# Performance work log

Measured on AMD Instinct MI355X. Metric: run time of the kernel, lower is better.

The kernel has to match this reference:

```python
"""Two post-norm (DeepNorm) hybrid layers of a flow-matching backbone over latent tokens.

Inputs:
  x      (BATCH, SEQ, D_MODEL)      noisy latent tokens, flattened grid t -> (t // GRID_W, t % GRID_W)
  c      (BATCH, D_MODEL)           per-sample conditioning vector (timestep + pooled condition)
  ctx    (BATCH, CTX_LEN, D_MODEL)  context tokens, an un-noised prefix passing through the same layers
  c_ctx  (D_MODEL,)                 learned constant conditioning vector used for the context tokens
  per-layer parameters stacked on a leading DEPTH axis.
Output:
  (BATCH, SEQ, D_MODEL) latent stream after DEPTH layers.

Each layer: adaLN modulation -> one combined input projection whose columns are split among three
parallel head groups (multi-head latent attention, differential attention, chunked spatial-gating MLP)
-> concatenation -> one output projection -> gated DeepNorm post-LayerNorm residual -> gated MLP with a
centred depthwise convolution -> gated DeepNorm post-LayerNorm residual.
Latent queries attend in one softmax over all context keys plus all latent keys; context queries attend to
context keys only. Context tokens carry no position; latent tokens use 2-D axial rotary positions.
"""
import math
import jax
import jax.numpy as jnp
from jax import lax

D_MODEL = 1024
BATCH = 2
SEQ = 8192
DEPTH = 2

CTX_LEN = 256
GRID_W = 64
D_MIX = D_MODEL
MLA_HEADS = 4
MLA_W = D_MIX // 2
MLA_DV = MLA_W // MLA_HEADS
MLA_NOPE = 128
MLA_ROPE = 64
Q_LORA = 384
KV_LORA = 256
DIFF_HEADS = 4
DIFF_W = D_MIX // 4
DIFF_DV = DIFF_W // DIFF_HEADS
DIFF_DQK = DIFF_DV // 2
CHUNK_W = D_MIX - MLA_W - DIFF_W
CHUNK_GROUPS = 4
CHUNK_GW = CHUNK_W // CHUNK_GROUPS
CHUNK = 128
D_FF = 2816
CONV_W = 3
Q_BLOCK = 128
ROPE_BASE = 10000.0
EPS = 1e-6
DN_ALPHA = (2 * DEPTH) ** 0.25
DN_BETA = (8 * DEPTH) ** -0.25
MLA_SCALE = (MLA_NOPE + MLA_ROPE) ** -0.5
DIFF_SCALE = DIFF_DQK ** -0.5
IN_SPLITS = [Q_LORA,
             Q_LORA + KV_LORA,
             Q_LORA + KV_LORA + MLA_ROPE,
             Q_LORA + KV_LORA + MLA_ROPE + DIFF_W,
             Q_LORA + KV_LORA + MLA_ROPE + 2 * DIFF_W,
             Q_LORA + KV_LORA + MLA_ROPE + 3 * DIFF_W]
IN_W = Q_LORA + KV_LORA + MLA_ROPE + 3 * DIFF_W + 2 * CHUNK_W


PARAM_NAMES = ["ada_w", "ada_b", "w_in", "mla_gq", "mla_wuq", "mla_gkv", "mla_wukv",
               "diff_lq1", "diff_lk1", "diff_lq2", "diff_lk2", "diff_subln_g",
               "sgu_ln_g", "sgu_ln_b", "sgu_ws", "sgu_bs", "w_o", "ln1_g", "ln1_b",
               "ffn_wup", "ffn_convw", "ffn_convb", "ffn_wdown", "ln2_g", "ln2_b"]


def layer_norm(x, g, b):
    xf = x.astype(jnp.float32)
    mu = jnp.mean(xf, -1, keepdims=True)
    var = jnp.mean(jnp.square(xf - mu), -1, keepdims=True)
    return ((xf - mu) * lax.rsqrt(var + EPS)).astype(x.dtype) * g + b


def rms_norm(x, g):
    xf = x.astype(jnp.float32)
    return (xf * lax.rsqrt(jnp.mean(xf * xf, -1, keepdims=True) + EPS)).astype(x.dtype) * g


def rope_1d(x, pos):
    n = x.shape[-1] // 2
    inv = ROPE_BASE ** (-jnp.arange(n, dtype=jnp.float32) / n)
    ang = pos.astype(jnp.float32)[:, None] * inv[None, :]
    cos = jnp.cos(ang)[None, :, None, :].astype(x.dtype)
    sin = jnp.sin(ang)[None, :, None, :].astype(x.dtype)
    x1, x2 = x[..., :n], x[..., n:]
    return jnp.concatenate([x1 * cos - x2 * sin, x2 * cos + x1 * sin], -1)


def axial_rope(x, rows, cols):
    half = x.shape[-1] // 2
    return jnp.concatenate([rope_1d(x[..., :half], rows), rope_1d(x[..., half:], cols)], -1)


def attention(q, k, v, scale):
    B, Sq, H, Dk = q.shape
    Dv = v.shape[-1]
    nblk = Sq // Q_BLOCK
    qb = jnp.moveaxis(q.reshape(B, nblk, Q_BLOCK, H, Dk), 1, 0)

    def one_block(qblk):
        s = jnp.einsum('bqhd,bkhd->bhqk', qblk, k).astype(jnp.float32) * scale
        p = jax.nn.softmax(s, axis=-1).astype(v.dtype)
        return jnp.einsum('bhqk,bkhd->bqhd', p, v)

    o = lax.map(one_block, qb)
    return jnp.moveaxis(o, 0, 1).reshape(B, Sq, H, Dv)


def project_stream(z, p, rows, cols):
    B, S, _ = z.shape
    if rows is None:
        rot = lambda t: t
    else:
        rot = lambda t: axial_rope(t, rows, cols)
    q_lat, kv_lat, k_r, dq, dk, dv, zch = jnp.split(z, IN_SPLITS, axis=-1)
    qm = (rms_norm(q_lat, p["mla_gq"]) @ p["mla_wuq"]).reshape(B, S, MLA_HEADS, MLA_NOPE + MLA_ROPE)
    qm = jnp.concatenate([qm[..., :MLA_NOPE], rot(qm[..., MLA_NOPE:])], -1)
    kvm = (rms_norm(kv_lat, p["mla_gkv"]) @ p["mla_wukv"]).reshape(B, S, MLA_HEADS, MLA_NOPE + MLA_DV)
    kr = rot(k_r[:, :, None, :])
    km = jnp.concatenate([kvm[..., :MLA_NOPE], jnp.broadcast_to(kr, (B, S, MLA_HEADS, MLA_ROPE))], -1)
    vm = kvm[..., MLA_NOPE:]

    def two_maps(t):
        t = t.reshape(B, S, DIFF_HEADS, 2, DIFF_DQK)
        return rot(jnp.swapaxes(t, 2, 3).reshape(B, S, 2 * DIFF_HEADS, DIFF_DQK))

    qd = two_maps(dq)
    kd = two_maps(dk)
    vd = jnp.tile(dv.reshape(B, S, DIFF_HEADS, DIFF_DV), (1, 1, 2, 1))
    return qm, km, vm, qd, kd, vd, zch


def chunk_mix(z, p):
    z = jax.nn.gelu(z)
    u, v = jnp.split(z, 2, axis=-1)
    v = layer_norm(v, p["sgu_ln_g"], p["sgu_ln_b"])
    B, S, _ = v.shape
    vg = v.reshape(B, S // CHUNK, CHUNK, CHUNK_GROUPS, CHUNK_GW)
    mixed = jnp.einsum('gpq,bnqgc->bnpgc', p["sgu_ws"], vg) + p["sgu_bs"].T[None, None, :, :, None]
    return u * mixed.reshape(B, S, CHUNK_W)


def mixer(h, hc, rows, cols, p, layer_idx, need_ctx):
    qm, km, vm, qd, kd, vd, zch = project_stream(h @ p["w_in"], p, rows, cols)
    qmc, kmc, vmc, qdc, kdc, vdc, zchc = project_stream(hc @ p["w_in"], p, None, None)
    lam_init = 0.8 - 0.6 * math.exp(-0.3 * layer_idx)
    lam = (jnp.exp(jnp.sum(p["diff_lq1"] * p["diff_lk1"]))
           - jnp.exp(jnp.sum(p["diff_lq2"] * p["diff_lk2"])) + lam_init)

    def merge(o_m, o_d, z_c):
        Bn, Sn = o_m.shape[:2]
        d = o_d[:, :, :DIFF_HEADS] - lam * o_d[:, :, DIFF_HEADS:]
        d = rms_norm(d, p["diff_subln_g"]) * (1.0 - lam_init)
        y = jnp.concatenate([o_m.reshape(Bn, Sn, MLA_W), d.reshape(Bn, Sn, DIFF_W), chunk_mix(z_c, p)], -1)
        return y @ p["w_o"]

    o_m = attention(qm, jnp.concatenate([kmc, km], 1), jnp.concatenate([vmc, vm], 1), MLA_SCALE)
    o_d = attention(qd, jnp.concatenate([kdc, kd], 1), jnp.concatenate([vdc, vd], 1), DIFF_SCALE)
    y = merge(o_m, o_d, zch)
    yc = None
    if need_ctx:
        yc = merge(attention(qmc, kmc, vmc, MLA_SCALE), attention(qdc, kdc, vdc, DIFF_SCALE), zchc)
    return y, yc


def dwconv3(h, w, b):
    hp = jnp.pad(h, ((0, 0), (1, 1), (0, 0)))
    return hp[:, :-2] * w[0] + hp[:, 1:-1] * w[1] + hp[:, 2:] * w[2] + b


def conv_ffn(h, p):
    u = dwconv3(h @ p["ffn_wup"], p["ffn_convw"], p["ffn_convb"])
    gate, val = jnp.split(u, 2, axis=-1)
    return (jax.nn.silu(gate) * val) @ p["ffn_wdown"]


def layer(x, xc, mod, modc, rows, cols, p, layer_idx, need_ctx):
    sh1, sc1, g1, sh2, sc2, g2 = jnp.split(mod, 6, axis=-1)
    csh1, csc1, cg1, csh2, csc2, cg2 = jnp.split(modc, 6, axis=-1)
    y, yc = mixer(x * (1.0 + sc1) + sh1, xc * (1.0 + csc1) + csh1, rows, cols, p, layer_idx, need_ctx)
    x = layer_norm(DN_ALPHA * x + g1 * y, p["ln1_g"], p["ln1_b"])
    x = layer_norm(DN_ALPHA * x + g2 * conv_ffn(x * (1.0 + sc2) + sh2, p), p["ln2_g"], p["ln2_b"])
    if need_ctx:
        xc = layer_norm(DN_ALPHA * xc + cg1 * yc, p["ln1_g"], p["ln1_b"])
        xc = layer_norm(DN_ALPHA * xc + cg2 * conv_ffn(xc * (1.0 + csc2) + csh2, p), p["ln2_g"], p["ln2_b"])
    return x, xc


def setup_inputs(seed: int = 0) -> dict:
    key = jax.random.key(seed)
    ks = iter(jax.random.split(key, 40))
    f32 = jnp.float32
    nrm = lambda shape, s: jax.random.normal(next(ks), shape, f32) * s
    gain = lambda shape: 1.0 + nrm(shape, 0.02)
    L = DEPTH
    return {
        "x": nrm((BATCH, SEQ, D_MODEL), 1.0),
        "c": nrm((BATCH, D_MODEL), 1.0),
        "ctx": nrm((BATCH, CTX_LEN, D_MODEL), 1.0),
        "c_ctx": nrm((D_MODEL,), 1.0),
        "ada_w": nrm((L, D_MODEL, 6 * D_MODEL), 0.5 * D_MODEL ** -0.5),
        "ada_b": nrm((L, 6 * D_MODEL), 0.02),
        "w_in": nrm((L, D_MODEL, IN_W), D_MODEL ** -0.5),
        "mla_gq": gain((L, Q_LORA)),
        "mla_wuq": nrm((L, Q_LORA, MLA_HEADS * (MLA_NOPE + MLA_ROPE)), Q_LORA ** -0.5),
        "mla_gkv": gain((L, KV_LORA)),
        "mla_wukv": nrm((L, KV_LORA, MLA_HEADS * (MLA_NOPE + MLA_DV)), KV_LORA ** -0.5),
        "diff_lq1": nrm((L, DIFF_DQK), 0.1),
        "diff_lk1": nrm((L, DIFF_DQK), 0.1),
        "diff_lq2": nrm((L, DIFF_DQK), 0.1),
        "diff_lk2": nrm((L, DIFF_DQK), 0.1),
        "diff_subln_g": gain((L, DIFF_DV)),
        "sgu_ln_g": gain((L, CHUNK_W)),
        "sgu_ln_b": nrm((L, CHUNK_W), 0.02),
        "sgu_ws": nrm((L, CHUNK_GROUPS, CHUNK, CHUNK), CHUNK ** -0.5),
        "sgu_bs": gain((L, CHUNK_GROUPS, CHUNK)),
        "w_o": nrm((L, D_MIX, D_MODEL), DN_BETA * D_MIX ** -0.5),
        "ln1_g": gain((L, D_MODEL)),
        "ln1_b": nrm((L, D_MODEL), 0.02),
        "ffn_wup": nrm((L, D_MODEL, 2 * D_FF), D_MODEL ** -0.5),
        "ffn_convw": nrm((L, CONV_W, 2 * D_FF), CONV_W ** -0.5),
        "ffn_convb": nrm((L, 2 * D_FF), 0.01),
        "ffn_wdown": nrm((L, D_FF, D_MODEL), DN_BETA * D_FF ** -0.5),
        "ln2_g": gain((L, D_MODEL)),
        "ln2_b": nrm((L, D_MODEL), 0.02),
    }


def reference(x, c, ctx, c_ctx, ada_w, ada_b, w_in, mla_gq, mla_wuq, mla_gkv, mla_wukv,
              diff_lq1, diff_lk1, diff_lq2, diff_lk2, diff_subln_g, sgu_ln_g, sgu_ln_b, sgu_ws, sgu_bs,
              w_o, ln1_g, ln1_b, ffn_wup, ffn_convw, ffn_convb, ffn_wdown, ln2_g, ln2_b):
    S = x.shape[1]
    ROWS = S // GRID_W
    rows = jnp.repeat(jnp.arange(ROWS, dtype=jnp.int32), GRID_W)
    cols = jnp.tile(jnp.arange(GRID_W, dtype=jnp.int32), ROWS)
    stacked = [ada_w, ada_b, w_in, mla_gq, mla_wuq, mla_gkv, mla_wukv,
               diff_lq1, diff_lk1, diff_lq2, diff_lk2, diff_subln_g,
               sgu_ln_g, sgu_ln_b, sgu_ws, sgu_bs, w_o, ln1_g, ln1_b,
               ffn_wup, ffn_convw, ffn_convb, ffn_wdown, ln2_g, ln2_b]
    s_c = jax.nn.silu(c)
    s_cc = jax.nn.silu(c_ctx)
    xc = ctx
    for l in range(DEPTH):
        p = {name: arr[l] for name, arr in zip(PARAM_NAMES, stacked)}
        mod = (s_c @ p["ada_w"] + p["ada_b"])[:, None, :]
        modc = (s_cc @ p["ada_w"] + p["ada_b"])[None, None, :]
        x, xc = layer(x, xc, mod, modc, rows, cols, p, l, l < DEPTH - 1)
    return x
```

## Files before the change

kernel.hip:

```cpp
#include <hip/hip_runtime.h>
#include <hip/hip_cooperative_groups.h>
#include <stdint.h>
#include <cstdio>
namespace cg = cooperative_groups;

typedef unsigned short bf16_t;
typedef short bf16x8 __attribute__((ext_vector_type(8)));
typedef float f32x16 __attribute__((ext_vector_type(16)));
typedef float f32x4 __attribute__((ext_vector_type(4)));
typedef float f32x2 __attribute__((ext_vector_type(2)));
typedef unsigned u32x4 __attribute__((ext_vector_type(4)));
typedef unsigned u32x2 __attribute__((ext_vector_type(2)));

constexpr int DM = 1024, NBATCH = 2, SEQ = 8192, CTX = 256, SB = SEQ + CTX  , T = NBATCH * SB  ;
constexpr int INW = 1984, DFF = 2816, NLAYER = 2;
constexpr int KP = 1088;
constexpr float EPS = 1e-6f;
constexpr float DN_ALPHA = 1.4142135623730951f;
constexpr float LOG2E = 1.4426950408889634f;
constexpr float QS_MLA = 0.07216878364870322f * LOG2E;
constexpr float QS_DIFF = 0.17677669529663687f * LOG2E;

constexpr size_t al256(size_t x) { return (x + 255) / 256 * 256; }
constexpr size_t W_IN = 0;
// ... 248 lines not shown
#pragma unroll
          for (int r = 0; r < 16; ++r) ut[(64 * wm + 32 * mb + crow(r, hi)) * 128 + 32 * nb + l31] = acc[mb][nb][r];
    }
    __syncthreads();
    post(h);
  }
  __syncthreads();
}

struct RowId { int r0; __device__ __forceinline__ int operator()(int i) const { return r0 + i; } };
struct RowHalo { int r0; __device__ __forceinline__ int operator()(int i) const { int r = r0 + i; r = r < 0 ? 0 : r; return r > T - 1 ? T - 1 : r; } };

__device__ __forceinline__ void transpose_item(const float* __restrict__ src, int ldsrc, int K  , bf16_t* __restrict__ dst, int kt, int ntile, int mode,
                               const float* __restrict__ kscale, float* tile) {
  const int tid = get_tid(), k0 = kt * 64, n0 = ntile * 64;
#pragma unroll
  for (int i = 0; i < 2; ++i) {
    const int kk = (tid >> 4) + 32 * i, n4 = (tid & 15) * 4, nn = n0 + n4;
    const int sc = mode == 1 ? (((nn & 63) < 32) ? (nn >> 6) * 32 + (nn & 31) : DFF + (nn >> 6) * 32 + (nn & 31)) : nn;
    f32x4 v = *(const f32x4*)(src + (size_t)(k0 + kk) * ldsrc + sc);
    if (kscale) { const float g = kscale[k0 + kk]; v *= g; }
    float* tp = tile + kk * 65 + n4; tp[0] = v[0]; tp[1] = v[1]; tp[2] = v[2]; tp[3] = v[3];
  }
  __syncthreads();
  {
    const int n = tid >> 3, kc = tid & 7; const float* tp = tile + (kc * 8) * 65 + n;
    u32x4 w; w[0] = cvtpk(tp[0], tp[65]); w[1] = cvtpk(tp[130], tp[195]); w[2] = cvtpk(tp[260], tp[325]); w[3] = cvtpk(tp[390], tp[455]);
    *(u32x4*)(dst + (size_t)(n0 + n) * K + k0 + kc * 8) = w;
  }
  __syncthreads();
}

__device__ __forceinline__ void phase0(PP pp, char* lds) {
  const int tid = get_tid();
  float* svec = (float*)lds; float* red = (float*)(lds + 12288); float* tile = (float*)(lds + 20480);
  for (int i = tid; i < 3072; i += 512) { const int v = i >> 10, k = i & 1023; const float val = v < 2 ? pp->c[v * 1024 + k] : pp->c_ctx[k]; svec[i] = silu_f(val); }
  __syncthreads();
  constexpr int N_ADA = 192, N_ROPE = 1, N_TR = 3000, N_SG = 16, PER_L = N_TR + N_SG;
  constexpr int N_ITEMS = N_ADA + N_ROPE + NLAYER * PER_L;
  for (int it = get_bid(); it < N_ITEMS; it += gridDim.x) {
    if (it < N_ADA) {
      const int l = it / 96, c0 = (it % 96) * 64, col = tid & 63, kg = tid >> 6;
      const float* wp = pp->ada_w + ((size_t)l * 1024 + kg * 128) * 6144 + c0 + col;
      float a0 = 0.f, a1 = 0.f, a2 = 0.f;
#pragma unroll 8
      for (int k = 0; k < 128; ++k) { const float w = wp[(size_t)k * 6144]; const int kk = kg * 128 + k; a0 += svec[kk] * w; a1 += svec[1024 + kk] * w; a2 += svec[2048 + kk] * w; }
      red[(kg * 3 + 0) * 64 + col] = a0; red[(kg * 3 + 1) * 64 + col] = a1; red[(kg * 3 + 2) * 64 + col] = a2;
      __syncthreads();
      if (tid < 192) { const int v = tid >> 6; float s = 0.f;
#pragma unroll
        for (int g = 0; g < 8; ++g) s += red[(g * 3 + v) * 64 + col];
        ((float*)(pp->ws + OFF_MOD))[(size_t)(l * 3 + v) * 6144 + c0 + col] = s + pp->ada_b[l * 6144 + c0 + col]; }
      __syncthreads();
    } else if (it < N_ADA + N_ROPE) {
      for (int e = tid; e < 128 * 24; e += 512) {
        const int pos = e / 24, i = e % 24; const bool big = i < 16; const int ii = big ? i : i - 16;
        const float inv = exp2f(-(float)ii / (big ? 16.f : 8.f) * 13.287712379549449f);
        const float ang = (float)pos * inv;
        const double a = (double)ang; const double n = rint(a * 0.15915494309189535); const float y = (float)(a - n * 6.283185307179586);
        f32x2 cs; cs[0] = cosf(y); cs[1] = sinf(y);
        if (big) ((f32x2*)(pp->ws + OFF_CS16))[pos * 16 + ii] = cs; else ((f32x2*)(pp->ws + OFF_CS8))[pos * 8 + ii] = cs;
      }
    } else {
      const int q = it - N_ADA - N_ROPE, l = q / PER_L; int t = q % PER_L;
      bf16_t* wl = (bf16_t*)(pp->ws + OFF_W) + (size_t)l * W_LAYER;
      if (t < 496) transpose_item(pp->w_in + (size_t)l * 1024 * INW, INW, KP, wl + W_IN, t % 16, t / 16, 0, nullptr, tile);
      else if (t < 568) { t -= 496; transpose_item(pp->mla_wuq + (size_t)l * 384 * 768, 768, 384, wl + W_UQ, t % 6, t / 6, 0, pp->mla_gq + l * 384, tile); }
      else if (t < 632) { t -= 568; transpose_item(pp->mla_wukv + (size_t)l * 256 * 1024, 1024, 256, wl + W_UKV, t % 4, t / 4, 0, pp->mla_gkv + l * 256, tile); }
      else if (t < 888) { t -= 632; transpose_item(pp->w_o + (size_t)l * 1024 * 1024, 1024, KP, wl + W_O, t % 16, t / 16, 0, nullptr, tile); }
      else if (t < 2296) { t -= 888; transpose_item(pp->ffn_wup + (size_t)l * 1024 * 5632, 5632, KP, wl + W_UP, t % 16, t / 16, 1, nullptr, tile); }
      else if (t < 3000) { t -= 2296; transpose_item(pp->ffn_wdown + (size_t)l * DFF * 1024, 1024, DFF, wl + W_DN, t % 44, t / 44, 0, nullptr, tile); }
      else { t -= 3000; const size_t idx = (size_t)t * 4096 + tid * 8; const float* s = pp->sgu_ws + (size_t)l * 65536 + idx;
        const f32x4 v0 = *(const f32x4*)s, v1 = *(const f32x4*)(s + 4);
        u32x4 w; w[0] = cvtpk(v0[0], v0[1]); w[1] = cvtpk(v0[2], v0[3]); w[2] = cvtpk(v1[0], v1[1]); w[3] = cvtpk(v1[2], v1[3]);
        *(u32x4*)(wl + W_SG + idx) = w; }
    }
  }
}

__device__ __forceinline__ void row_pass(PP pp, int mode, const float* __restrict__ lg, const float* __restrict__ lb, int lm, int shc, int scc, bool want_h, bool skip_ctx, bool alpha_ctx) {
  const int lane = get_tid() & 63, wid = get_tid() >> 6;
  const float* mod = (const float*)(pp->ws + OFF_MOD) + (size_t)lm * 3 * 6144;
  bf16_t* hmod = (bf16_t*)(pp->ws + OFF_HMOD);
  const int tstep = gridDim.x * 8;
  auto src_of = [&](int t) -> const float* { const int b = t / SB, j = t - b * SB;
    return mode == 0 ? (j < CTX ? pp->ctx + (size_t)(b * CTX + j) * DM : pp->x + (size_t)(b * SEQ + j - CTX) * DM) : (const float*)xrow(pp, t); };
  f32x4 vn[4];
  { const int t0 = get_bid() * 8 + wid; if (t0 < T) { const float* s0 = src_of(t0);
#pragma unroll
      for (int i = 0; i < 4; ++i) vn[i] = *(const f32x4*)(s0 + (i * 64 + lane) * 4); } }
  for (int t = get_bid() * 8 + wid; t < T; t += tstep) {
    const int b = t / SB, j = t - b * SB; const bool isctx = j < CTX;
    f32x4 v[4];
#pragma unroll
    for (int i = 0; i < 4; ++i) v[i] = vn[i];
    if (t + tstep < T) { const float* s1 = src_of(t + tstep);
#pragma unroll
      for (int i = 0; i < 4; ++i) vn[i] = *(const f32x4*)(s1 + (i * 64 + lane) * 4); }
    if (isctx && skip_ctx) continue;
    float* xr = xrow(pp, t);
    if (mode == 1) {
      float s = 0.f;
#pragma unroll
      for (int i = 0; i < 4; ++i) s += (v[i][0] + v[i][1]) + (v[i][2] + v[i][3]);
#pragma unroll
      for (int o = 32; o > 0; o >>= 1) s += __shfl_xor(s, o);
      const float mu = s * (1.f / 1024.f);
      float q = 0.f;
#pragma unroll
      for (int i = 0; i < 4; ++i) { v[i] -= mu; q += (v[i][0] * v[i][0] + v[i][1] * v[i][1]) + (v[i][2] * v[i][2] + v[i][3] * v[i][3]); }
#pragma unroll
      for (int o = 32; o > 0; o >>= 1) q += __shfl_xor(q, o);
      const float rstd = rsqrtf(q * (1.f / 1024.f) + EPS);
#pragma unroll
      for (int i = 0; i < 4; ++i) { const int c = (i * 64 + lane) * 4; const f32x4 g = *(const f32x4*)(lg + c), bb = *(const f32x4*)(lb + c); v[i] = v[i] * rstd * g + bb; }
    }
    { const float sca = (isctx && alpha_ctx) ? DN_ALPHA : 1.f;
#pragma unroll
      for (int i = 0; i < 4; ++i) *(f32x4*)(xr + (i * 64 + lane) * 4) = v[i] * sca; }
    if (want_h) {
      if (lane == 0) { float z0 = 0.f; asm volatile("" : "+v"(z0)); f32x2 z; z[0] = z0; z[1] = z0; *(f32x2*)(pp->ws + OFF_SSQ + (size_t)t * 8) = z; }
      const float* mv = mod + (size_t)(isctx ? 2 : b) * 6144;
#pragma unroll
      for (int i = 0; i < 4; ++i) { const int c = (i * 64 + lane) * 4; const f32x4 sh = *(const f32x4*)(mv + shc * 1024 + c), sc = *(const f32x4*)(mv + scc * 1024 + c);
        const f32x4 h = v[i] * (sc + 1.f) + sh; u32x2 w; w[0] = cvtpk(h[0], h[1]); w[1] = cvtpk(h[2], h[3]); *(u32x2*)(hmod + (size_t)t * KP + c) = w; }
    }
  }
}

__device__ __forceinline__ void dump_tile(f32x16 (&acc)[2][2], int rbase, int cl, float* ut, int c31, int hi) {
#pragma unroll
  for (int mb = 0; mb < 2; ++mb)
#pragma unroll
    for (int nb = 0; nb < 2; ++nb)
#pragma unroll
      for (int r = 0; r < 16; ++r) ut[(rbase + 32 * mb + crow(r, hi)) * 128 + cl + 32 * nb + c31] = acc[mb][nb][r];
}
__device__ __forceinline__ u32x4 pack8f(const f32x4 a, const f32x4 b) { u32x4 w; w[0] = cvtpk(a[0], a[1]); w[1] = cvtpk(a[2], a[3]); w[2] = cvtpk(b[0], b[1]); w[3] = cvtpk(b[2], b[3]); return w; }
__device__ __forceinline__ void rope8(f32x4& a, f32x4& b, const f32x4 pa, const f32x4 pb, const f32x2* cs, bool upper) {
  const float sg = upper ? 1.f : -1.f;
#pragma unroll
  for (int e = 0; e < 4; ++e) { const f32x2 c0 = cs[e], c1 = cs[4 + e]; a[e] = a[e] * c0[0] + sg * pa[e] * c0[1]; b[e] = b[e] * c1[0] + sg * pb[e] * c1[1]; }
}
template <int NCOL>
__device__ __forceinline__ void store_transposed(const float* ut, int lc0, bf16_t* dst  , const float* rscale) {
  const int tid = get_tid(), col = tid & (NCOL - 1), rc0 = tid / NCOL;
#pragma unroll 2
  for (int rc = rc0; rc < 32; rc += 512 / NCOL) {
    float v[8];
#pragma unroll
    for (int e = 0; e < 8; ++e) { v[e] = ut[(rc * 8 + e) * 128 + lc0 + col]; if (rscale) v[e] *= rscale[rc * 8 + e]; }
    u32x4 w; w[0] = cvtpk(v[0], v[1]); w[1] = cvtpk(v[2], v[3]); w[2] = cvtpk(v[4], v[5]); w[3] = cvtpk(v[6], v[7]);
    *(u32x4*)(dst + (size_t)col * SB + rc * 8) = w;
  }
}

__device__ __forceinline__ void phase_win(PP pp, int l, char* lds) {
  const bf16_t* A = (const bf16_t*)(pp->ws + OFF_HMOD);
  const bf16_t* Bt = (const bf16_t*)(pp->ws + OFF_W) + (size_t)l * W_LAYER + W_IN;
  bf16_t* zq = (bf16_t*)(pp->ws + OFF_ZQ); bf16_t* Kr = (bf16_t*)(pp->ws + OFF_KR); bf16_t* Qd = (bf16_t*)(pp->ws + OFF_QD); bf16_t* Kd = (bf16_t*)(pp->ws + OFF_KD);
  bf16_t* VdT = (bf16_t*)(pp->ws + OFF_VDT); bf16_t* zc = (bf16_t*)(pp->ws + OFF_ZC);
  const f32x2* cs16 = (const f32x2*)(pp->ws + OFF_CS16); const f32x2* cs8 = (const f32x2*)(pp->ws + OFF_CS8);
  const int tid = get_tid(), lane = tid & 63, c31 = lane & 31, hi = lane >> 5;
  float* ut = (float*)lds;
  const bool xmap = gridDim.x == 256; const int xq = get_bid() & 7, xj = get_bid() >> 3;
  for (int it0 = get_bid(); it0 < 64 * 8 + 32; it0 += gridDim.x) {
    const int it = (xmap && it0 < 512) ? ((xq * 8 + (((it0 >> 8) * 32 + xj) >> 3)) << 3) + (xj & 7) : it0;
    const bool lat = it < 512; const int mi = it >> 3;
    const int mt = lat ? (mi >> 5) * 33 + 1 + (mi & 31) : ((it - 512) >> 4) * 33, nt2 = it & 7, ntc = (it - 512) & 15;
    const int row0 = mt * 256, b = mt / 33, j0 = row0 - b * SB; const bool isctx = !lat;
    auto post_nt = [&](int nt) {
    {
      const int cc = tid & 15, seg = 2 * nt + (cc >> 3), col = nt * 128 + cc * 8;
      if (seg < 31 && !(seg >= 19 && seg < 23)) {
#pragma unroll 2
        for (int i = 0; i < 8; ++i) {
          const int row = (tid >> 4) + 32 * i, t = row0 + row; const float* up = ut + row * 128 + cc * 8;
          f32x4 va = *(const f32x4*)up, vb = *(const f32x4*)(up + 4);
          if (seg < 10) { *(u32x4*)(zq + (size_t)t * 640 + col) = pack8f(va, vb);
            float ss = (va[0] * va[0] + va[1] * va[1]) + (va[2] * va[2] + va[3] * va[3]) + (vb[0] * vb[0] + vb[1] * vb[1]) + (vb[2] * vb[2] + vb[3] * vb[3]);
            ss += __shfl_xor(ss, 1); ss += __shfl_xor(ss, 2); ss += __shfl_xor(ss, 4);
            if ((cc & 7) == 0) atomicAdd((float*)(pp->ws + OFF_SSQ) + (size_t)t * 2 + (seg < 6 ? 0 : 1), ss); }
          else if (seg == 10) {
// ... 91 lines not shown
        {
          const int r = tid >> 2, q4 = tid & 3; const bf16_t* rp = zc + (size_t)(t0 + r) * 512 + 256 + g * 64 + q4 * 16;
          const float mu = st[2 * r], rs = st[2 * r + 1];
          const float* lg = pp->sgu_ln_g + l * 256 + g * 64 + q4 * 16; const float* lb = pp->sgu_ln_b + l * 256 + g * 64 + q4 * 16;
#pragma unroll
          for (int i = 0; i < 2; ++i) { const u32x4 w = *(const u32x4*)(rp + i * 8);
#pragma unroll
            for (int e = 0; e < 4; ++e) { const int c = i * 8 + 2 * e;
              vT[(q4 * 16 + c) * 136 + r] = f2bf((bflo(w[e]) - mu) * rs * lg[c] + lb[c]);
              vT[(q4 * 16 + c + 1) * 136 + r] = f2bf((bfhi(w[e]) - mu) * rs * lg[c + 1] + lb[c + 1]); } }
        }
        __syncthreads();
        if (wid < 4) {
          f32x16 a0 = {}, a1 = {};
          const bf16_t* wrow = Ws + ((size_t)g * 128 + 32 * wid + c31) * 128 + hi * 8;
#pragma unroll
          for (int ks = 0; ks < 8; ++ks) {
            const bf16x8 a = *(const bf16x8*)(wrow + ks * 16);
            const bf16x8 b0 = *(const bf16x8*)((const char*)vT + (c31) * 272 + ks * 32 + hi * 16);
            const bf16x8 b1 = *(const bf16x8*)((const char*)vT + (32 + c31) * 272 + ks * 32 + hi * 16);
            a0 = __builtin_amdgcn_mfma_f32_32x32x16_bf16(a, b0, a0, 0, 0, 0);
            a1 = __builtin_amdgcn_mfma_f32_32x32x16_bf16(a, b1, a1, 0, 0, 0);
          }
#pragma unroll
          for (int r = 0; r < 16; ++r) { const int pr = 32 * wid + crow(r, hi); const float bs = pp->sgu_bs[(l * 4 + g) * 128 + pr];
            const size_t t = (size_t)(t0 + pr);
            const float u0 = bf2f(zc[t * 512 + g * 64 + c31]), u1 = bf2f(zc[t * 512 + g * 64 + 32 + c31]);
            Y[t * KP + 768 + g * 64 + c31] = f2bf(u0 * (a0[r] + bs)); Y[t * KP + 768 + g * 64 + 32 + c31] = f2bf(u1 * (a1[r] + bs)); }
        }
        __syncthreads();
      }
    }
  }
}

__device__ __forceinline__ bf16x8 pack8(const f32x16& pv, int base) {
  u32x4 w; w[0] = cvtpk(pv[base], pv[base + 1]); w[1] = cvtpk(pv[base + 2], pv[base + 3]); w[2] = cvtpk(pv[base + 4], pv[base + 5]); w[3] = cvtpk(pv[base + 6], pv[base + 7]);
  return *(bf16x8*)&w;
}
__device__ __forceinline__ bf16x8 ld_vfrag(const char* base) { return *(const bf16x8*)base; }
__device__ __forceinline__ int kperm(int r) { return (r & ~12) | ((r & 4) << 1) | ((r & 8) >> 1); }

constexpr int MLA_KS = 400, MLA_KBYTES = 64 * MLA_KS, VT_S = 144, MLA_VBYTES = 128 * VT_S, MLA_STAGE = MLA_KBYTES + MLA_VBYTES;
constexpr int DF_KS = 144, DF_KBYTES = 64 * DF_KS, DF_VBYTES = 64 * VT_S, DF_STAGE = DF_KBYTES + DF_VBYTES;

template <int NKS>
__device__ __forceinline__ f32x16 qk_tile(const char* krow, const bf16x8* qf, const f32x16& negm) {
  f32x16 p = __builtin_amdgcn_mfma_f32_32x32x16_bf16(*(const bf16x8*)krow, qf[0], negm, 0, 0, 0);
#pragma unroll
  for (int ks = 1; ks < NKS; ++ks) p = __builtin_amdgcn_mfma_f32_32x32x16_bf16(*(const bf16x8*)(krow + ks * 32), qf[ks], p, 0, 0, 0);
  return p;
}
template <int NOB>
__device__ __forceinline__ void sm_pv(f32x16& p, const char* vrow, f32x16& negm, float& m, f32x16& lacc, f32x16* oT, bool first, f32x16* pend) {
  float pm = p[0];
#pragma unroll
  for (int r = 1; r < 16; ++r) pm = fmaxf(pm, p[r]);
  if (first || !__all(pm <= 8.f)) {
    const float pmx = fmaxf(pm, __shfl_xor(pm, 32));
    const float d = first ? pmx : fmaxf(pmx, 0.f);
    if (!first) { const float alpha = fexp2(-d); lacc *= alpha;
#pragma unroll
      for (int nb = 0; nb < NOB; ++nb) oT[nb] *= alpha; }
    m += d;
#pragma unroll
    for (int r = 0; r < 16; ++r) { negm[r] = -m; p[r] -= d; }
    if (pend) {
#pragma unroll
      for (int r = 0; r < 16; ++r) (*pend)[r] -= d; }
  }
#pragma unroll
  for (int r = 0; r < 16; ++r) p[r] = fexp2(p[r]);
  const bf16x8 pb0 = pack8(p, 0), pb1 = pack8(p, 8);
  const bf16x8 ones = {0x3F80, 0x3F80, 0x3F80, 0x3F80, 0x3F80, 0x3F80, 0x3F80, 0x3F80};
  lacc = __builtin_amdgcn_mfma_f32_32x32x16_bf16(ones, pb0, lacc, 0, 0, 0);
  lacc = __builtin_amdgcn_mfma_f32_32x32x16_bf16(ones, pb1, lacc, 0, 0, 0);
#pragma unroll
  for (int nb = 0; nb < NOB; ++nb) {
    oT[nb] = __builtin_amdgcn_mfma_f32_32x32x16_bf16(ld_vfrag(vrow + nb * 32 * VT_S), pb0, oT[nb], 0, 0, 0);
    oT[nb] = __builtin_amdgcn_mfma_f32_32x32x16_bf16(ld_vfrag(vrow + nb * 32 * VT_S + 32), pb1, oT[nb], 0, 0, 0);
  }
}

template <int NOB>
__device__ __forceinline__ void sm_pv_sv(f32x16& p, const char* vrow, f32x16& negm, float& m, float& l, f32x16* oT, bool first) {
  float pm = p[0];
#pragma unroll
  for (int r = 1; r < 16; ++r) pm = fmaxf(pm, p[r]);
  if (first || !__all(pm <= 8.f)) {
    const float pmx = fmaxf(pm, __shfl_xor(pm, 32));
    const float d = first ? pmx : fmaxf(pmx, 0.f);
    if (!first) { const float alpha = fexp2(-d); l *= alpha;
#pragma unroll
      for (int nb = 0; nb < NOB; ++nb) oT[nb] *= alpha; }
    m += d;
#pragma unroll
    for (int r = 0; r < 16; ++r) { negm[r] = -m; p[r] -= d; }
  }
  float ps = 0.f;
#pragma unroll
  for (int r = 0; r < 16; ++r) { p[r] = fexp2(p[r]); ps += p[r]; }
  l += ps;
  const bf16x8 pb0 = pack8(p, 0), pb1 = pack8(p, 8);
#pragma unroll
  for (int nb = 0; nb < NOB; ++nb) {
    oT[nb] = __builtin_amdgcn_mfma_f32_32x32x16_bf16(ld_vfrag(vrow + nb * 32 * VT_S), pb0, oT[nb], 0, 0, 0);
    oT[nb] = __builtin_amdgcn_mfma_f32_32x32x16_bf16(ld_vfrag(vrow + nb * 32 * VT_S + 32), pb1, oT[nb], 0, 0, 0);
  }
}

template <int NOB>
__device__ __forceinline__ void sm_pv_valu(f32x16& p, const char* vrow, float& m, float& l, f32x16* oT, bool first) {
  float pm = p[0];
#pragma unroll
  for (int r = 1; r < 16; ++r) pm = fmaxf(pm, p[r]);
  if (first || !__all(pm <= m + 8.f)) {
    const float pmx = fmaxf(pm, __shfl_xor(pm, 32));
    const float mn = first ? pmx : fmaxf(m, pmx);
    if (!first) { const float alpha = fexp2(m - mn); l *= alpha;
#pragma unroll
      for (int nb = 0; nb < NOB; ++nb) oT[nb] *= alpha; }
    m = mn;
  }
  float ps = 0.f;
#pragma unroll
  for (int r = 0; r < 16; ++r) { p[r] = fexp2(p[r] - m); ps += p[r]; }
  l += ps;
  const bf16x8 pb0 = pack8(p, 0), pb1 = pack8(p, 8);
#pragma unroll
  for (int nb = 0; nb < NOB; ++nb) {
    oT[nb] = __builtin_amdgcn_mfma_f32_32x32x16_bf16(ld_vfrag(vrow + nb * 32 * VT_S), pb0, oT[nb], 0, 0, 0);
    oT[nb] = __builtin_amdgcn_mfma_f32_32x32x16_bf16(ld_vfrag(vrow + nb * 32 * VT_S + 32), pb1, oT[nb], 0, 0, 0);
  }
}

__device__ __forceinline__ void attn_mla_item(PP pp, int b, int h, int tq0, int NT, char* lds) {
  const bf16_t* Qm = (const bf16_t*)(pp->ws + OFF_QM); const bf16_t* Km = (const bf16_t*)(pp->ws + OFF_KM); const bf16_t* Kr = (const bf16_t*)(pp->ws + OFF_KR);
  const bf16_t* VmT = (const bf16_t*)(pp->ws + OFF_VMT) + (size_t)(b * 4 + h) * 128 * SB; bf16_t* Y = (bf16_t*)(pp->ws + OFF_Y);
  const int tid = get_tid(), lane = tid & 63, wid = tid >> 6, c31 = lane & 31, hi = lane >> 5;
  const int tk0 = b * SB;
  bf16x8 qf[12];
  { const bf16_t* qp = Qm + (size_t)(tq0 + 32 * wid + c31) * 768 + h * 192 + hi * 8;
#pragma unroll
    for (int ks = 0; ks < 12; ++ks) qf[ks] = *(const bf16x8*)(qp + ks * 16); }
  f32x16 oT[4];
#pragma unroll
  for (int nb = 0; nb < 4; ++nb)
#pragma unroll
    for (int r = 0; r < 16; ++r) oT[nb][r] = 0.f;
  float m = 0.f, l = 0.f; f32x16 negm;
#pragma unroll
  for (int r = 0; r < 16; ++r) negm[r] = 0.f;
  u32x4 rk0, rk1, rk2, rv0, rv1;
  int kkey[3], kc[3];
#pragma unroll
  for (int i = 0; i < 3; ++i) { const int id = tid + 512 * i; kkey[i] = id / 24; kc[i] = id % 24; }
  const int vdv0 = tid >> 3, vkc = tid & 7;
#define A_KSRC(i, key0) (kc[i] < 16 ? Km + (size_t)(tk0 + (key0) + kkey[i]) * 512 + h * 128 + kc[i] * 8 : Kr + (size_t)(tk0 + (key0) + kkey[i]) * 64 + (kc[i] - 16) * 8)
#define A_LOAD(key0) do { rk0 = *(const u32x4*)A_KSRC(0, key0); rk1 = *(const u32x4*)A_KSRC(1, key0); rk2 = *(const u32x4*)A_KSRC(2, key0); \
    rv0 = *(const u32x4*)(VmT + (size_t)vdv0 * SB + (key0) + vkc * 8); rv1 = *(const u32x4*)(VmT + (size_t)(vdv0 + 64) * SB + (key0) + vkc * 8); } while (0)
#define A_STORE(s) do { char* kb_ = lds + (s) * MLA_STAGE; char* vb_ = kb_ + MLA_KBYTES; \
    *(u32x4*)(kb_ + kkey[0] * MLA_KS + kc[0] * 16) = rk0; *(u32x4*)(kb_ + kkey[1] * MLA_KS + kc[1] * 16) = rk1; *(u32x4*)(kb_ + kkey[2] * MLA_KS + kc[2] * 16) = rk2; \
    { char* d_ = vb_ + vdv0 * VT_S + vkc * 16; *(u32x4*)d_ = rv0; *(u32x4*)(d_ + 64 * VT_S) = rv1; } } while (0)
  A_LOAD(0); A_STORE(0); __syncthreads();
  for (int t = 0; t < NT; ++t) {
    const int s = t & 1;
    if (t + 1 < NT) A_LOAD((t + 1) * 64);
    const char* kb = lds + s * MLA_STAGE; const char* vb = kb + MLA_KBYTES;
    const char* ka = kb + kperm(c31) * MLA_KS + hi * 16; const char* va = vb + c31 * VT_S + hi * 16;
    f32x16 pa = qk_tile<12>(ka, qf, negm);
    sm_pv_sv<4>(pa, va, negm, m, l, oT, t == 0);
    f32x16 pbb = qk_tile<12>(ka + 32 * MLA_KS, qf, negm);
    sm_pv_sv<4>(pbb, va + 64, negm, m, l, oT, false);
    if (t + 1 < NT) A_STORE(s ^ 1);
    __syncthreads();
  }
#undef A_KSRC
#undef A_LOAD
#undef A_STORE
  l += __shfl_xor(l, 32);
  const float il = 1.f / l;
  bf16_t* yp = Y + (size_t)(tq0 + 32 * wid + c31) * KP + h * 128;
#pragma unroll
  for (int nb = 0; nb < 4; ++nb)
#pragma unroll
    for (int i4 = 0; i4 < 4; ++i4) { u32x2 w; w[0] = cvtpk(oT[nb][4 * i4] * il, oT[nb][4 * i4 + 1] * il); w[1] = cvtpk(oT[nb][4 * i4 + 2] * il, oT[nb][4 * i4 + 3] * il);
      *(u32x2*)(yp + 32 * nb + 8 * i4 + 4 * hi) = w; }
}

__device__ __forceinline__ void attn_diff_item(PP pp, int l, int b, int h, int tq0, int NT, float lam, float lam_init, char* lds) {
  const bf16_t* Qd = (const bf16_t*)(pp->ws + OFF_QD); const bf16_t* Kd = (const bf16_t*)(pp->ws + OFF_KD);
  const bf16_t* VdT = (const bf16_t*)(pp->ws + OFF_VDT) + (size_t)(b * 4 + h) * 64 * SB; bf16_t* Y = (bf16_t*)(pp->ws + OFF_Y);
  const int tid = get_tid(), lane = tid & 63, wid = tid >> 6, c31 = lane & 31, hi = lane >> 5;
  const int tk0 = b * SB;
  bf16x8 qf[2][2];
  { const bf16_t* qp = Qd + (size_t)(tq0 + 32 * wid + c31) * 256 + h * 64 + hi * 8;
#pragma unroll
    for (int mp = 0; mp < 2; ++mp)
#pragma unroll
      for (int ks = 0; ks < 2; ++ks) qf[mp][ks] = *(const bf16x8*)(qp + mp * 32 + ks * 16); }
  f32x16 oA[2], oB[2];
#pragma unroll
  for (int nb = 0; nb < 2; ++nb)
#pragma unroll
    for (int r = 0; r < 16; ++r) { oA[nb][r] = 0.f; oB[nb][r] = 0.f; }
  float mA = 0.f, mB = 0.f, lA = 0.f, lB = 0.f; f32x16 negA, negB;
#pragma unroll
  for (int r = 0; r < 16; ++r) { negA[r] = 0.f; negB[r] = 0.f; }
  u32x4 rk, rv;
  const int kkey = tid >> 3, kch = tid & 7;
#define D_LOAD(key0) do { rk = *(const u32x4*)(Kd + (size_t)(tk0 + (key0) + kkey) * 256 + h * 64 + kch * 8); rv = *(const u32x4*)(VdT + (size_t)kkey * SB + (key0) + kch * 8); } while (0)
#define D_STORE(s) do { char* kb_ = lds + (s) * DF_STAGE; char* vb_ = kb_ + DF_KBYTES; *(u32x4*)(kb_ + kkey * DF_KS + kch * 16) = rk; \
    *(u32x4*)(vb_ + kkey * VT_S + kch * 16) = rv; } while (0)
  D_LOAD(0); D_STORE(0); __syncthreads();
  for (int t = 0; t < NT; ++t) {
    const int s = t & 1;
    if (t + 1 < NT) D_LOAD((t + 1) * 64);
    const char* kb = lds + s * DF_STAGE; const char* vb = kb + DF_KBYTES;
    const char* ka = kb + kperm(c31) * DF_KS + hi * 16; const char* va = vb + c31 * VT_S + hi * 16;
    f32x16 pA0 = qk_tile<2>(ka, qf[0], negA);
    f32x16 pB0 = qk_tile<2>(ka + 64, qf[1], negB);
    sm_pv_sv<2>(pA0, va, negA, mA, lA, oA, t == 0);
    f32x16 pA1 = qk_tile<2>(ka + 32 * DF_KS, qf[0], negA);
    sm_pv_sv<2>(pB0, va, negB, mB, lB, oB, t == 0);
    f32x16 pB1 = qk_tile<2>(ka + 32 * DF_KS + 64, qf[1], negB);
    sm_pv_sv<2>(pA1, va + 64, negA, mA, lA, oA, false);
    sm_pv_sv<2>(pB1, va + 64, negB, mB, lB, oB, false);
    if (t + 1 < NT) D_STORE(s ^ 1);
    __syncthreads();
  }
#undef D_LOAD
#undef D_STORE
  lA += __shfl_xor(lA, 32); lB += __shfl_xor(lB, 32);
  const float ia = 1.f / lA, ib = lam / lB;
  float ss = 0.f;
#pragma unroll
  for (int nb = 0; nb < 2; ++nb)
#pragma unroll
    for (int r = 0; r < 16; ++r) { const float d = oA[nb][r] * ia - oB[nb][r] * ib; oA[nb][r] = d; ss += d * d; }
  ss += __shfl_xor(ss, 32);
  const float rs = rsqrtf(ss * (1.f / 64.f) + EPS) * (1.f - lam_init);
  const float* g = pp->subln_g + l * 64;
  bf16_t* yp = Y + (size_t)(tq0 + 32 * wid + c31) * KP + 512 + h * 64;
#pragma unroll
  for (int nb = 0; nb < 2; ++nb)
#pragma unroll
    for (int i4 = 0; i4 < 4; ++i4) { const int dv = 32 * nb + 8 * i4 + 4 * hi; const f32x4 gg = *(const f32x4*)(g + dv);
      u32x2 w; w[0] = cvtpk(oA[nb][4 * i4] * rs * gg[0], oA[nb][4 * i4 + 1] * rs * gg[1]); w[1] = cvtpk(oA[nb][4 * i4 + 2] * rs * gg[2], oA[nb][4 * i4 + 3] * rs * gg[3]);
      *(u32x2*)(yp + dv) = w; }
}

__device__ __forceinline__ void phase_attn(PP pp, int l, bool need_ctx, char* lds) {
  const int n_items = 256 + (need_ctx ? 8 : 0);
  for (int it = get_bid(); it < n_items; it += gridDim.x) {
    const int bh = it & 7, b = bh >> 2, h = bh & 3; const bool lat = it < 256;
    attn_mla_item(pp, b, h, lat ? b * SB + CTX + (it >> 3) * 256 : b * SB, lat ? SB / 64 : CTX / 64, lds);
  }
  float d1 = 0.f, d2 = 0.f;
#pragma unroll 1
  for (int i = 0; i < 32; ++i) { d1 += pp->lq1[l * 32 + i] * pp->lk1[l * 32 + i]; d2 += pp->lq2[l * 32 + i] * pp->lk2[l * 32 + i]; }
  const float lam_init = 0.8f - 0.6f * __expf(-0.3f * (float)l);
  const float lam = __expf(d1) - __expf(d2) + lam_init;
  for (int it = get_bid(); it < n_items; it += gridDim.x) {
    const int bh = it & 7, b = bh >> 2, h = bh & 3; const bool lat = it < 256;
    attn_diff_item(pp, l, b, h, lat ? b * SB + CTX + (it >> 3) * 256 : b * SB, lat ? SB / 64 : CTX / 64, lam, lam_init, lds);
  }
}

__device__ __forceinline__ void phase_res_gemm(PP pp, int l, const bf16_t* A, int K, int ld, const bf16_t* Bt, int gchunk, bool skip_ctx, char* lds) {
  const float* mod = (const float*)(pp->ws + OFF_MOD) + (size_t)l * 3 * 6144;
  const int tid = get_tid(), lane = tid & 63, c31 = lane & 31, hi = lane >> 5;
  float* ut = (float*)lds;
  for (int it0 = get_bid(); it0 < 64 * 4; it0 += gridDim.x) {
    const int it = gridDim.x == 256 ? (((it0 & 7) * 8 + (it0 >> 5)) << 2) + ((it0 >> 3) & 3) : it0;
    const int mi = it >> 2, nt2 = it & 3, mt = (mi >> 5) * 33 + 1 + (mi & 31), row0 = mt * 256, b = mt / 33;
    const float* gv = mod + (size_t)b * 6144 + gchunk * 1024;
    auto post = [&](int h) {
      const int cc = tid & 15, col = nt2 * 256 + h * 128 + cc * 8;
      const f32x4 g0 = *(const f32x4*)(gv + col), g1 = *(const f32x4*)(gv + col + 4);
#pragma unroll 2
      for (int i = 0; i < 8; ++i) {
        const int row = (tid >> 4) + 32 * i; const float* up = ut + row * 128 + cc * 8;
        float* xp = xrow(pp, row0 + row) + col;
        const f32x4 ua = *(const f32x4*)up, ub = *(const f32x4*)(up + 4);
        f32x4 xa = *(const f32x4*)xp, xb = *(const f32x4*)(xp + 4);
        xa = xa * DN_ALPHA + g0 * ua; xb = xb * DN_ALPHA + g1 * ub;
        *(f32x4*)xp = xa; *(f32x4*)(xp + 4) = xb;
      }
    };
    gemm_tile256b(A, ld, RowId{row0}, Bt, ld, nt2 * 256, K, lds, post);
  }
  if (!skip_ctx) {
    const float* gv = mod + (size_t)2 * 6144 + gchunk * 1024;
    const int Kc = K >> 2;
    for (int it = get_bid(); it < 64; it += gridDim.x) {
      const int sp = it & 3, nt = (it >> 2) & 7, row0 = (it >> 5) * 33 * 256;
      auto epi = [&](f32x16 (&acc)[2][2], int rbase, int cbase) {
#pragma unroll
        for (int mb = 0; mb < 2; ++mb)
#pragma unroll
          for (int nb = 0; nb < 2; ++nb) { const int col = cbase + 32 * nb + c31; const float g = gv[col];
#pragma unroll
            for (int r = 0; r < 16; ++r) atomicAdd(xrow(pp, row0 + rbase + 32 * mb + crow(r, hi)) + col, g * acc[mb][nb][r]); }
      };
      gemm_tile(A + sp * Kc, ld, RowId{row0}, Bt + sp * Kc, ld, nt * 128, Kc, lds, epi);
    }
  }
}

__device__ __forceinline__ void phase_ffn_up(PP pp, int l, char* lds) {
  const bf16_t* A = (const bf16_t*)(pp->ws + OFF_HMOD);
// ... 173 lines not shown
```

Baseline: 2.804 ms.

## Double differential-attention key tile to 128 and drop row-pass prefetch

The differential attention loop now stages 128 keys per iteration instead of 64, halving the number of barriers and LDS stage swaps. It uses a wider V-transpose row stride in LDS, passed through a new template parameter. Separately, the row pass drops its software register prefetch of the next row and loads each row directly. This lowers register pressure, at the cost of exposing load latency. The larger stages need more LDS and assume NT is even.

```diff
diff --git a/kernel.hip b/kernel.hip
--- a/kernel.hip
+++ b/kernel.hip
@@ -354,23 +354,14 @@
   const int lane = get_tid() & 63, wid = get_tid() >> 6;
   const float* mod = (const float*)(pp->ws + OFF_MOD) + (size_t)lm * 3 * 6144;
   bf16_t* hmod = (bf16_t*)(pp->ws + OFF_HMOD);
-  const int tstep = gridDim.x * 8;
-  auto src_of = [&](int t) -> const float* { const int b = t / SB, j = t - b * SB;
-    return mode == 0 ? (j < CTX ? pp->ctx + (size_t)(b * CTX + j) * DM : pp->x + (size_t)(b * SEQ + j - CTX) * DM) : (const float*)xrow(pp, t); };
-  f32x4 vn[4];
-  { const int t0 = get_bid() * 8 + wid; if (t0 < T) { const float* s0 = src_of(t0);
-#pragma unroll
-      for (int i = 0; i < 4; ++i) vn[i] = *(const f32x4*)(s0 + (i * 64 + lane) * 4); } }
-  for (int t = get_bid() * 8 + wid; t < T; t += tstep) {
+  for (int t = get_bid() * 8 + wid; t < T; t += gridDim.x * 8) {
     const int b = t / SB, j = t - b * SB; const bool isctx = j < CTX;
-    f32x4 v[4];
-#pragma unroll
-    for (int i = 0; i < 4; ++i) v[i] = vn[i];
-    if (t + tstep < T) { const float* s1 = src_of(t + tstep);
-#pragma unroll
-      for (int i = 0; i < 4; ++i) vn[i] = *(const f32x4*)(s1 + (i * 64 + lane) * 4); }
     if (isctx && skip_ctx) continue;
     float* xr = xrow(pp, t);
+    const float* src = mode == 0 ? (isctx ? pp->ctx + (size_t)(b * CTX + j) * DM : pp->x + (size_t)(b * SEQ + j - CTX) * DM) : xr;
+    f32x4 v[4];
+#pragma unroll
+    for (int i = 0; i < 4; ++i) v[i] = *(const f32x4*)(src + (i * 64 + lane) * 4);
     if (mode == 1) {
       float s = 0.f;
 #pragma unroll
@@ -628,7 +619,7 @@
   }
 }
 
-template <int NOB>
+template <int NOB, int VS = VT_S>
 __device__ __forceinline__ void sm_pv_sv(f32x16& p, const char* vrow, f32x16& negm, float& m, float& l, f32x16* oT, bool first) {
   float pm = p[0];
 #pragma unroll
@@ -650,8 +641,8 @@
   const bf16x8 pb0 = pack8(p, 0), pb1 = pack8(p, 8);
 #pragma unroll
   for (int nb = 0; nb < NOB; ++nb) {
-    oT[nb] = __builtin_amdgcn_mfma_f32_32x32x16_bf16(ld_vfrag(vrow + nb * 32 * VT_S), pb0, oT[nb], 0, 0, 0);
-    oT[nb] = __builtin_amdgcn_mfma_f32_32x32x16_bf16(ld_vfrag(vrow + nb * 32 * VT_S + 32), pb1, oT[nb], 0, 0, 0);
+    oT[nb] = __builtin_amdgcn_mfma_f32_32x32x16_bf16(ld_vfrag(vrow + nb * 32 * VS), pb0, oT[nb], 0, 0, 0);
+    oT[nb] = __builtin_amdgcn_mfma_f32_32x32x16_bf16(ld_vfrag(vrow + nb * 32 * VS + 32), pb1, oT[nb], 0, 0, 0);
   }
 }
 
@@ -753,26 +744,33 @@
   float mA = 0.f, mB = 0.f, lA = 0.f, lB = 0.f; f32x16 negA, negB;
 #pragma unroll
   for (int r = 0; r < 16; ++r) { negA[r] = 0.f; negB[r] = 0.f; }
-  u32x4 rk, rv;
+  constexpr int DV2S = 272, D2K = 128 * DF_KS, D2STAGE = D2K + 64 * DV2S;
+  u32x4 rk, rk2, rv, rv2;
   const int kkey = tid >> 3, kch = tid & 7;
-#define D_LOAD(key0) do { rk = *(const u32x4*)(Kd + (size_t)(tk0 + (key0) + kkey) * 256 + h * 64 + kch * 8); rv = *(const u32x4*)(VdT + (size_t)kkey * SB + (key0) + kch * 8); } while (0)
-#define D_STORE(s) do { char* kb_ = lds + (s) * DF_STAGE; char* vb_ = kb_ + DF_KBYTES; *(u32x4*)(kb_ + kkey * DF_KS + kch * 16) = rk; \
-    *(u32x4*)(vb_ + kkey * VT_S + kch * 16) = rv; } while (0)
+#define D_LOAD(key0) do { const bf16_t* kp_ = Kd + (size_t)(tk0 + (key0) + kkey) * 256 + h * 64 + kch * 8; rk = *(const u32x4*)kp_; rk2 = *(const u32x4*)(kp_ + 64 * 256); \
+    const bf16_t* vp_ = VdT + (size_t)kkey * SB + (key0) + kch * 8; rv = *(const u32x4*)vp_; rv2 = *(const u32x4*)(vp_ + 64); } while (0)
+#define D_STORE(s) do { char* kb_ = lds + (s) * D2STAGE; char* vb_ = kb_ + D2K; *(u32x4*)(kb_ + kkey * DF_KS + kch * 16) = rk; *(u32x4*)(kb_ + (kkey + 64) * DF_KS + kch * 16) = rk2; \
+    *(u32x4*)(vb_ + kkey * DV2S + kch * 16) = rv; *(u32x4*)(vb_ + kkey * DV2S + 128 + kch * 16) = rv2; } while (0)
+  const int NT2 = NT >> 1;
   D_LOAD(0); D_STORE(0); __syncthreads();
-  for (int t = 0; t < NT; ++t) {
+  for (int t = 0; t < NT2; ++t) {
     const int s = t & 1;
-    if (t + 1 < NT) D_LOAD((t + 1) * 64);
-    const char* kb = lds + s * DF_STAGE; const char* vb = kb + DF_KBYTES;
-    const char* ka = kb + kperm(c31) * DF_KS + hi * 16; const char* va = vb + c31 * VT_S + hi * 16;
-    f32x16 pA0 = qk_tile<2>(ka, qf[0], negA);
-    f32x16 pB0 = qk_tile<2>(ka + 64, qf[1], negB);
-    sm_pv_sv<2>(pA0, va, negA, mA, lA, oA, t == 0);
-    f32x16 pA1 = qk_tile<2>(ka + 32 * DF_KS, qf[0], negA);
-    sm_pv_sv<2>(pB0, va, negB, mB, lB, oB, t == 0);
-    f32x16 pB1 = qk_tile<2>(ka + 32 * DF_KS + 64, qf[1], negB);
-    sm_pv_sv<2>(pA1, va + 64, negA, mA, lA, oA, false);
-    sm_pv_sv<2>(pB1, va + 64, negB, mB, lB, oB, false);
-    if (t + 1 < NT) D_STORE(s ^ 1);
+    if (t + 1 < NT2) D_LOAD((t + 1) * 128);
+    const char* kb = lds + s * D2STAGE; const char* vb = kb + D2K;
+#pragma unroll
+    for (int sub = 0; sub < 2; ++sub) {
+      const char* ka = kb + (kperm(c31) + 64 * sub) * DF_KS + hi * 16; const char* va = vb + c31 * DV2S + hi * 16 + 128 * sub;
+      const bool f0 = (t == 0) && (sub == 0);
+      f32x16 pA0 = qk_tile<2>(ka, qf[0], negA);
+      f32x16 pB0 = qk_tile<2>(ka + 64, qf[1], negB);
+      sm_pv_sv<2, DV2S>(pA0, va, negA, mA, lA, oA, f0);
+      f32x16 pA1 = qk_tile<2>(ka + 32 * DF_KS, qf[0], negA);
+      sm_pv_sv<2, DV2S>(pB0, va, negB, mB, lB, oB, f0);
+      f32x16 pB1 = qk_tile<2>(ka + 32 * DF_KS + 64, qf[1], negB);
+      sm_pv_sv<2, DV2S>(pA1, va + 64, negA, mA, lA, oA, false);
+      sm_pv_sv<2, DV2S>(pB1, va + 64, negB, mB, lB, oB, false);
+    }
+    if (t + 1 < NT2) D_STORE(s ^ 1);
     __syncthreads();
   }
 #undef D_LOAD
```

Measured after the change: 2.785 ms. Within noise of the previous version (-0.7%).
